# Optimization experiments

Measured on AMD Instinct MI355X. Metric: run time of the kernel, lower is better.

The kernel has to match this reference:

```python
import jax, jax.numpy as jnp
from jax import lax
import numpy as np

D_MODEL = 1024
BATCH = 16
SEQ = 256
DEPTH = 4
DEC_BATCH = 4
DEC_SEQ = 1024
PAST_LEN = 256

GRID_W = 64
N_MIXERS = 3
N_MLA = (DEPTH + 2) // N_MIXERS
N_CONV = (DEPTH + 1) // N_MIXERS
N_SSD = DEPTH // N_MIXERS

MLA_HEADS = 16
QK_NOPE = 64
QK_ROPE = 32
QK_DIM = QK_NOPE + QK_ROPE
V_HEAD = 64
Q_LORA = 384
KV_LORA = 256
ROPE_AXIS = QK_ROPE // 2
ROPE_BASE = 10000.0
Q_BLOCK = 128

CONV_WIDTH = 31

SSD_INNER = 2 * D_MODEL
SSD_HEADDIM = 64
SSD_HEADS = SSD_INNER // SSD_HEADDIM
SSD_GROUPS = 4
SSD_STATE = 128
SSD_CONV = 5
SSD_CONV_DIM = SSD_INNER + 2 * SSD_GROUPS * SSD_STATE
SSD_IN_DIM = SSD_INNER + SSD_CONV_DIM + 2 * SSD_HEADS
CHUNK = 128

FFN_HIDDEN = ((8 * D_MODEL + 3 * 256 - 1) // (3 * 256)) * 256
EPS = 1e-6


def rmsnorm(x, g):
    x32 = x.astype(jnp.float32)
    y = x32 * lax.rsqrt(jnp.mean(x32 * x32, axis=-1, keepdims=True) + EPS)
    return (y * g.astype(jnp.float32)).astype(x.dtype)


def layernorm(x, g, b):
    x32 = x.astype(jnp.float32)
    xc = x32 - jnp.mean(x32, axis=-1, keepdims=True)
    y = xc * lax.rsqrt(jnp.mean(xc * xc, axis=-1, keepdims=True) + EPS)
    return (y * g.astype(jnp.float32) + b.astype(jnp.float32)).astype(x.dtype)


def adaln(cond, w, b):
    return jnp.split(jax.nn.silu(cond) @ w + b, 6, axis=-1)


def modulate(h, shift, scale):
    return h * (1 + scale) + shift


def swiglu(h, w_in, w_out):
    a, u = jnp.split(h @ w_in, 2, axis=-1)
    return (jax.nn.silu(a) * u) @ w_out


def axial_angles(n_tok):
    rows = n_tok // GRID_W
    row = jnp.repeat(jnp.arange(rows, dtype=jnp.float32), GRID_W)
    col = jnp.tile(jnp.arange(GRID_W, dtype=jnp.float32), rows)
    inv = ROPE_BASE ** (-jnp.arange(0, ROPE_AXIS, 2, dtype=jnp.float32) / ROPE_AXIS)
    return row[:, None] * inv, col[:, None] * inv


def rotate_half(x, ang):
    m = ang.shape[-1]
    cos = jnp.cos(ang)[:, None, :].astype(x.dtype)
    sin = jnp.sin(ang)[:, None, :].astype(x.dtype)
    x1, x2 = x[..., :m], x[..., m:]
    return jnp.concatenate([x1 * cos - x2 * sin, x2 * cos + x1 * sin], axis=-1)


def axial_rope(x, ang_r, ang_c):
    pe = x[..., QK_NOPE:]
    return jnp.concatenate([x[..., :QK_NOPE], rotate_half(pe[..., :ROPE_AXIS], ang_r),
                            rotate_half(pe[..., ROPE_AXIS:], ang_c)], axis=-1)


def attention(q, k, v):
    b, tq, h, dk = q.shape
    scale = dk ** -0.5
    qb = q.reshape(b, tq // Q_BLOCK, Q_BLOCK, h, dk).transpose(1, 0, 2, 3, 4)

    def block(qi):
        s = jnp.einsum('bqhd,bkhd->bhqk', qi, k).astype(jnp.float32) * scale
        p = jax.nn.softmax(s, axis=-1).astype(v.dtype)
        return jnp.einsum('bhqk,bkhd->bqhd', p, v)

    o = lax.map(block, qb)
    return o.transpose(1, 0, 2, 3, 4).reshape(b, tq, h, v.shape[-1])


def mla_queries(h, w_dq, g_q, w_uq, g_qn):
    b, t, _ = h.shape
    q = (rmsnorm(h @ w_dq, g_q) @ w_uq).reshape(b, t, MLA_HEADS, QK_DIM)
    return rmsnorm(q, g_qn)


def mla_kv_latent(h, w_dkv, g_kv):
    kv = h @ w_dkv
    return rmsnorm(kv[..., :KV_LORA], g_kv), kv[..., KV_LORA:]


def mla_keys_values(ckv, kpe, w_ukv, g_kn):
    b, s, _ = ckv.shape
    kv = (ckv @ w_ukv).reshape(b, s, MLA_HEADS, QK_NOPE + V_HEAD)
    k_pe = jnp.broadcast_to(kpe[:, :, None, :], (b, s, MLA_HEADS, QK_ROPE))
    k = jnp.concatenate([kv[..., :QK_NOPE], k_pe], axis=-1)
    return rmsnorm(k, g_kn), kv[..., QK_NOPE:]


def mla_output(q, k, v, w_o):
    b, t = q.shape[:2]
    return attention(q, k, v).reshape(b, t, MLA_HEADS * V_HEAD) @ w_o


def mla_context(h, w_dq, g_q, w_uq, w_dkv, g_kv, w_ukv, g_qn, g_kn, w_o):
    q = mla_queries(h, w_dq, g_q, w_uq, g_qn)
    ckv, kpe = mla_kv_latent(h, w_dkv, g_kv)
    k, v = mla_keys_values(ckv, kpe, w_ukv, g_kn)
    return mla_output(q, k, v, w_o), ckv, kpe


def mla_latent(h, ckv_ctx, kpe_ctx, ang_r, ang_c, w_dq, g_q, w_uq, w_dkv, g_kv, w_ukv, g_qn, g_kn, w_o):
    q = axial_rope(mla_queries(h, w_dq, g_q, w_uq, g_qn), ang_r, ang_c)
    ckv, kpe = mla_kv_latent(h, w_dkv, g_kv)
    k_l, v_l = mla_keys_values(ckv, kpe, w_ukv, g_kn)
    k_l = axial_rope(k_l, ang_r, ang_c)
    k_c, v_c = mla_keys_values(ckv_ctx, kpe_ctx, w_ukv, g_kn)
    k = jnp.concatenate([k_c, k_l], axis=1)
    v = jnp.concatenate([v_c, v_l], axis=1)
    return mla_output(q, k, v, w_o)


def depthwise_conv(x, w, b):
    pad = (w.shape[0] - 1) // 2
    y = lax.conv_general_dilated(x, w[:, None, :], window_strides=(1,), padding=[(pad, pad)],
                                 dimension_numbers=('NWC', 'WIO', 'NWC'),
                                 feature_group_count=x.shape[-1])
    return y + b


def conv_module(h, w_pw1, b_pw1, w_dw, b_dw, g_ln, b_ln, w_pw2, b_pw2):
    a, g = jnp.split(h @ w_pw1 + b_pw1, 2, axis=-1)
    u = a * jax.nn.sigmoid(g)
    u = jax.nn.silu(layernorm(depthwise_conv(u, w_dw, b_dw), g_ln, b_ln))
    return u @ w_pw2 + b_pw2


def ssd_scan(x, dt, a, bm, cm, d_skip, h0):
    f32 = jnp.float32
    b, L, H, P = x.shape
    G, N = bm.shape[-2:]
    R = H // G
    nc = L // CHUNK
    xr = x.astype(f32).reshape(b, nc, CHUNK, G, R, P)
    dtr = dt.reshape(b, nc, CHUNK, G, R)
    br = bm.astype(f32).reshape(b, nc, CHUNK, G, N)
    cr = cm.astype(f32).reshape(b, nc, CHUNK, G, N)
    a_cum = jnp.cumsum(dtr * a.reshape(G, R), axis=2)
    xdt = xr * dtr[..., None]
    ac = jnp.moveaxis(a_cum, 2, -1)
    seg = ac[..., :, None] - ac[..., None, :]
    lower = jnp.tril(jnp.ones((CHUNK, CHUNK), dtype=bool))
    lmat = jnp.exp(jnp.where(lower, seg, -jnp.inf))
    cb = jnp.einsum('bcign,bcjgn->bcgij', cr, br)
    y_diag = jnp.einsum('bcgrij,bcjgrp->bcigrp', cb[:, :, :, None] * lmat, xdt)
    decay_in = jnp.exp(a_cum[:, :, -1:] - a_cum)
    states = jnp.einsum('bcjgn,bcjgrp->bcgrpn', br, xdt * decay_in[..., None])
    chunk_decay = jnp.exp(a_cum[:, :, -1])

    def step(hc, inp):
        st, dec = inp
        return hc * dec[..., None, None] + st, hc

    h_fin, h_prev = lax.scan(step, h0.astype(f32).reshape(b, G, R, P, N),
                             (jnp.moveaxis(states, 1, 0), jnp.moveaxis(chunk_decay, 1, 0)))
    h_prev = jnp.moveaxis(h_prev, 0, 1)
    y_off = jnp.einsum('bcign,bcgrpn->bcigrp', cr, h_prev) * jnp.exp(a_cum)[..., None]
    y = y_diag + y_off + xr * d_skip.astype(f32).reshape(G, R)[..., None]
    return y.reshape(b, L, H, P).astype(x.dtype), h_fin.reshape(b, H, P, N).astype(x.dtype)


def ssd_mixer(h, h0, w_in, w_conv, b_conv, dt_bias, a_log, d_skip, g_norm, w_out):
    b, t, _ = h.shape
    zxbcdt = h @ w_in
    z = zxbcdt[..., :SSD_INNER]
    xbc = jax.nn.silu(depthwise_conv(zxbcdt[..., SSD_INNER:SSD_INNER + SSD_CONV_DIM], w_conv, b_conv))
    dt_raw = zxbcdt[..., SSD_INNER + SSD_CONV_DIM:].reshape(b, t, 2, SSD_HEADS).astype(jnp.float32)
    gn = SSD_GROUPS * SSD_STATE
    x = xbc[..., :SSD_INNER].reshape(b, t, SSD_HEADS, SSD_HEADDIM)
    bm = xbc[..., SSD_INNER:SSD_INNER + gn].reshape(b, t, SSD_GROUPS, SSD_STATE)
    cm = xbc[..., SSD_INNER + gn:].reshape(b, t, SSD_GROUPS, SSD_STATE)
    dt = jax.nn.softplus(dt_raw + dt_bias.astype(jnp.float32))
    a = -jnp.exp(a_log.astype(jnp.float32))
    flip = lambda u: jnp.flip(u, axis=1)
    y_f, s_f = ssd_scan(x, dt[:, :, 0], a[0], bm, cm, d_skip[0], h0[:, 0])
    y_b, s_b = ssd_scan(flip(x), flip(dt[:, :, 1]), a[1], flip(bm), flip(cm), d_skip[1], h0[:, 1])
    y = (y_f + flip(y_b)).reshape(b, t, SSD_INNER)
    yz = (y * jax.nn.silu(z)).reshape(b, t, SSD_GROUPS, SSD_INNER // SSD_GROUPS)
    y = rmsnorm(yz, g_norm.reshape(SSD_GROUPS, SSD_INNER // SSD_GROUPS)).reshape(b, t, SSD_INNER)
    return y @ w_out, jnp.stack([s_f, s_b], axis=1)


def setup_inputs(seed: int = 0) -> dict:
    key = jax.random.key(seed)
    ks = iter(jax.random.split(key, 48))
    f32 = jnp.float32
    D = D_MODEL

    def nrm(shape, scale=1.0):
        return jax.random.normal(next(ks), shape, f32) * scale

    def gain(shape):
        return 1.0 + nrm(shape, 0.05)

    dt0 = jnp.exp(jax.random.uniform(next(ks), (N_SSD, 2, SSD_HEADS), f32,
                                     minval=np.log(0.001), maxval=np.log(0.1)))
    return {
        'x_prompt': nrm((BATCH, SEQ, D)),
        'x_sample': nrm((DEC_BATCH, DEC_SEQ, D)),
        'cache_ckv': nrm((DEC_BATCH, N_MLA, PAST_LEN, KV_LORA)),
        'cache_kpe': nrm((DEC_BATCH, N_MLA, PAST_LEN, QK_ROPE)),
        'state_ssm': nrm((DEC_BATCH, N_SSD, 2, SSD_HEADS, SSD_HEADDIM, SSD_STATE), 0.1),
        'c': nrm((DEC_BATCH, D)),
        'c_ctx': nrm((D,)),
        'w_ada': nrm((DEPTH, D, 6 * D), 0.5 * D ** -0.5),
        'b_ada': nrm((DEPTH, 6 * D), 0.02),
        'g_norm1': gain((DEPTH, D)),
        'g_norm2': gain((DEPTH, D)),
        'mla_w_dq': nrm((N_MLA, D, Q_LORA), D ** -0.5),
        'mla_g_q': gain((N_MLA, Q_LORA)),
        'mla_w_uq': nrm((N_MLA, Q_LORA, MLA_HEADS * QK_DIM), Q_LORA ** -0.5),
        'mla_w_dkv': nrm((N_MLA, D, KV_LORA + QK_ROPE), D ** -0.5),
        'mla_g_kv': gain((N_MLA, KV_LORA)),
        'mla_w_ukv': nrm((N_MLA, KV_LORA, MLA_HEADS * (QK_NOPE + V_HEAD)), KV_LORA ** -0.5),
        'mla_g_qn': gain((N_MLA, QK_DIM)),
        'mla_g_kn': gain((N_MLA, QK_DIM)),
        'mla_w_o': nrm((N_MLA, MLA_HEADS * V_HEAD, D), (MLA_HEADS * V_HEAD) ** -0.5),
        'cv_w_pw1': nrm((N_CONV, D, 2 * D), D ** -0.5),
        'cv_b_pw1': nrm((N_CONV, 2 * D), 0.02),
        'cv_w_dw': nrm((N_CONV, CONV_WIDTH, D), CONV_WIDTH ** -0.5),
        'cv_b_dw': nrm((N_CONV, D), 0.02),
        'cv_g_ln': gain((N_CONV, D)),
# ... rest of the reference not shown
```

## Files before the change

kernel.hip:

```cpp
#include <hip/hip_runtime.h>
#include <cstdint>
#include <cstdio>

constexpr int DM = 1024, T = 8192, TP = 4096;
constexpr int NCTX = 1024;
constexpr int QL = 384, KVL = 256, ROPE = 32, NOPE = 64, QKD = 96, VH = 64, NH = 16;
constexpr int FFH = 2816;
constexpr int SSI = 2048, SSH = 32, SSP = 64, SSN = 128, SSG = 4, SSCD = 3072, SSIN = 5184;
constexpr float EPS = 1e-6f;
constexpr size_t OUT_YP = 0, OUT_CKV = 8388608, OUT_KPE = 10485760, OUT_SSM = 10747904;

__device__ __forceinline__ int cond_of_row(int r) { return r < TP ? 0 : 1 + ((r - TP) >> 10); }
__device__ __forceinline__ void row_pos(int r, int& t, int& L) { if (r < TP) { t = r & 255; L = 256; } else { t = (r - TP) & 1023; L = 1024; } }
__device__ __forceinline__ float softplus_f(float x) { return fmaxf(x, 0.f) + log1pf(expf(-fabsf(x))); }

__device__ __forceinline__ float rope_inv(int i) { return i == 0 ? 1.f : i == 1 ? 0.31622776601683794f : i == 2 ? 0.1f : i == 3 ? 0.031622776601683794f : i == 4 ? 0.01f : i == 5 ? 0.0031622776601683794f : i == 6 ? 0.001f : 0.00031622776601683794f; }

__device__ __forceinline__ int olane() { int l; asm volatile("v_mbcnt_lo_u32_b32 %0, -1, 0\n\tv_mbcnt_hi_u32_b32 %0, -1, %0" : "=v"(l)); return l; }
__device__ __forceinline__ int obid() { int b = blockIdx.x; asm volatile("" : "+s"(b)); return b; }
namespace pg8 {
#define PG8_LAS __attribute__((address_space(3)))
typedef unsigned short bf16_t;
typedef short bf16x8 __attribute__((ext_vector_type(8)));
typedef float f32x4 __attribute__((ext_vector_type(4)));
typedef unsigned u32x4 __attribute__((ext_vector_type(4)));
constexpr int BM = 256, BK = 64, HALF = 128, HTB = HALF * BK * 2  , STAGE_BYTES = 8 * HTB, NXCD = 8, WGM = 8;

__host__ __device__ __forceinline__ int lds_byte(int r, int c) { const int st = (r >> 4) * 2 + (c >> 5), rr = r & 15, cc = c & 31, ob = rr * 64 + cc * 2; return st * 1024 + (ob ^ (((ob >> 9) & 1) << 5)); }
__host__ __device__ __forceinline__ void stage_rc(int b, int& R, int& C) { const int st = b / 1024, sb = b % 1024, swz = sb ^ (((sb >> 9) & 1) << 5); R = (st >> 1) * 16 + swz / 64; C = (st & 1) * 32 + (swz % 64) / 2; }
__host__ __device__ __forceinline__ int perm32(int rho) { const int n = rho >> 4, i = rho & 15; return 8 * (i >> 2) + 4 * n + (i & 3); }

struct Unit { int pm, pn; };
struct Gemm { const bf16_t* A; const bf16_t* Bt; int M, N, K; };

struct StaticOrder {
    int nM, nN, nwg, G, c;
    __host__ __device__ void init(int M, int N, int G_, int c_) { nM = M / BM; nN = N / BM; nwg = nM * nN; G = G_; c = c_; }
    __host__ __device__ bool next(int i, Unit& u) const {
        const long L = (long)i * G + c; if (L >= nwg) return false;
        int wgid = (int)L; { const int q = nwg / NXCD, r = nwg % NXCD, xcd = wgid % NXCD, off = wgid / NXCD; wgid = (xcd < r ? xcd * (q + 1) : r * (q + 1) + (xcd - r) * q) + off; }
        const int nig = WGM * nN, gid = wgid / nig, fm = gid * WGM, gsz = (nM - fm) < WGM ? (nM - fm) : WGM;
        u.pm = fm + ((wgid % nig) % gsz); u.pn = (wgid % nig) / gsz; return true;
    }
    __device__ __forceinline__ void a_ready(const Unit&) const {}
    __device__ __forceinline__ void done(const Unit&) const {}
};
__device__ __forceinline__ unsigned cvt_pk_bf16(float lo, float hi) { unsigned r; asm volatile("v_cvt_pk_bf16_f32 %0, %1, %2" : "=v"(r) : "v"(lo), "v"(hi)); return r; }
typedef unsigned u32x2 __attribute__((ext_vector_type(2)));
#define PG8_GAS __attribute__((address_space(1)))
__device__ __forceinline__ void st16(void* p, u32x4 v) { *(PG8_GAS u32x4*)p = v; }
__device__ __forceinline__ void st16f(void* p, f32x4 v) { *(PG8_GAS f32x4*)p = v; }
__device__ __forceinline__ void st8(void* p, u32x2 v) { *(PG8_GAS u32x2*)p = v; }
__device__ __forceinline__ f32x4 ld16f(const float* p) { return *(const PG8_GAS f32x4*)p; }
__device__ __forceinline__ float ld4f(const float* p) { return *(const PG8_GAS float*)p; }
__device__ __forceinline__ float fast_sigmoid(float x) { return __builtin_amdgcn_rcpf(1.f + __builtin_amdgcn_exp2f(-1.4426950408889634f * x)); }
__device__ __forceinline__ unsigned cvt_pk_bf16_p(float lo, float hi) { unsigned r; asm("v_cvt_pk_bf16_f32 %0, %1, %2" : "=v"(r) : "v"(lo), "v"(hi)); return r; }
template <int MODE> __device__ __forceinline__ void glu8(const f32x4 a0, const f32x4 g0, const f32x4 a1, const f32x4 g1, f32x4& o0, f32x4& o1) {
    const f32x4 t0 = (MODE == 0 ? a0 : g0) * -1.4426950408889634f, t1 = (MODE == 0 ? a1 : g1) * -1.4426950408889634f;
    f32x4 e0, e1, r0, r1;
#pragma unroll
    for (int j = 0; j < 4; ++j) { e0[j] = __builtin_amdgcn_exp2f(t0[j]); e1[j] = __builtin_amdgcn_exp2f(t1[j]); }
    const f32x4 d0 = e0 + 1.f, d1 = e1 + 1.f;
#pragma unroll
    for (int j = 0; j < 4; ++j) { r0[j] = __builtin_amdgcn_rcpf(d0[j]); r1[j] = __builtin_amdgcn_rcpf(d1[j]); }
    if (MODE == 0) { o0 = a0 * g0 * r0; o1 = a1 * g1 * r1; } else { o0 = a0 * r0; o1 = a1 * r1; }
}

constexpr int SW_LD = 5632;
__device__ __forceinline__ int cond_of_pm(int pm) { return pm < 16 ? 0 : 1 + ((pm - 16) >> 2); }
__device__ __forceinline__ void stage_rstat_sw(const float* rstat, const float* sw, const Unit& u, int slot, int wid, int lane, PG8_LAS unsigned char* tabs) {
    PG8_LAS unsigned char* tab = tabs + slot * 2048;
    if (wid < 4) __builtin_amdgcn_global_load_lds((const unsigned*)(rstat + u.pm * BM + wid * 64 + lane), (PG8_LAS unsigned*)(tab + wid * 256), 4, 0, 0);
    else __builtin_amdgcn_global_load_lds((const unsigned*)(sw + (size_t)cond_of_pm(u.pm) * SW_LD + u.pn * BM + (wid - 4) * 64 + lane), (PG8_LAS unsigned*)(tab + 1024 + (wid - 4) * 256), 4, 0, 0);
}
template <int NBJ> struct EpiF32 {
    static constexpr bool PERM = false, AFTER_DRAIN = false, STAGE_IN = false;
    float* C; int ldc; const float* rstat; const float* sw;
    __device__ __forceinline__ void operator()(const f32x4 (&acc)[2][2][4][2], const Unit& u, int wr_, int wc_, int fr_, int fq_, const PG8_LAS unsigned char* tab) const {
        const int t_ = olane(), wr = wr_, wc = wc_, fr = t_ & 15, fq = t_ >> 4; (void)fr_; (void)fq_; (void)tab;
        const int row0 = u.pm * BM + wr * 64 + fr, col0 = u.pn * (HALF * NBJ) + wc * 32 + 4 * fq;
#pragma unroll
        for (int ai = 0; ai < 2; ++ai)
#pragma unroll
            for (int m = 0; m < 4; ++m) { float* rowp = C + (size_t)(row0 + ai * HALF + m * 16) * ldc + col0;
                const float rs = rstat ? __builtin_amdgcn_rsqf(ld4f(rstat + row0 + ai * HALF + m * 16) * (1.f / 1024) + 1e-6f) : 1.f; const float* swp = sw ? sw + (size_t)cond_of_pm(u.pm) * SW_LD + col0 : nullptr;
#pragma unroll
                for (int bj = 0; bj < NBJ; ++bj)
#pragma unroll
                    for (int n = 0; n < 2; ++n) { f32x4 v = acc[ai][bj][m][n] * rs; if (swp) v += ld16f(swp + bj * HALF + n * 16); st16f(rowp + bj * HALF + n * 16, v); } }
    }
};
struct EpiBf16P {
    static constexpr bool PERM = true, AFTER_DRAIN = false, STAGE_IN = false;
    bf16_t* O; int ldc;
    __device__ __forceinline__ void operator()(const f32x4 (&acc)[2][2][4][2], const Unit& u, int wr_, int wc_, int fr_, int fq_, const PG8_LAS unsigned char* tab) const {
        const int t_ = olane(), wr = wr_, wc = wc_, fr = t_ & 15, fq = t_ >> 4; (void)fr_; (void)fq_; (void)tab;
        const int row0 = u.pm * BM + wr * 64 + fr, col0 = u.pn * BM + wc * 32 + 8 * fq;
#pragma unroll
        for (int ai = 0; ai < 2; ++ai)
#pragma unroll
            for (int m = 0; m < 4; ++m) { bf16_t* rowp = O + (size_t)(row0 + ai * HALF + m * 16) * ldc + col0;
#pragma unroll
                for (int bj = 0; bj < 2; ++bj) { const f32x4 v0 = acc[ai][bj][m][0], v1 = acc[ai][bj][m][1]; u32x4 w;
                    w.x = cvt_pk_bf16(v0[0], v0[1]); w.y = cvt_pk_bf16(v0[2], v0[3]); w.z = cvt_pk_bf16(v1[0], v1[1]); w.w = cvt_pk_bf16(v1[2], v1[3]);
                    st16(rowp + bj * HALF, w); } }
    }
};
struct EpiSsdIn {
    static constexpr bool PERM = true, AFTER_DRAIN = false, STAGE_IN = true;
    bf16_t* Z; bf16_t* XP; float* DT; const float* rstat; const float* sw;
    __device__ __forceinline__ void stage_in(const Unit& u, int slot, int wid, int lane, PG8_LAS unsigned char* tabs) const { stage_rstat_sw(rstat, sw, u, slot, wid, lane, tabs); }
    __device__ __forceinline__ void operator()(const f32x4 (&acc)[2][2][4][2], const Unit& u, int wr_, int wc_, int fr_, int fq_, const PG8_LAS unsigned char* tab) const {
        const int t_ = olane(), wr = wr_, wc = wc_, fr = t_ & 15, fq = t_ >> 4; (void)fr_; (void)fq_;
        const int row0 = u.pm * BM + wr * 64 + fr;
        const PG8_LAS float* trs = (const PG8_LAS float*)tab + wr * 64 + fr; const PG8_LAS float* swp = (const PG8_LAS float*)(tab + 1024) + wc * 32 + 8 * fq;
        if (u.pn < 20) {
            bf16_t* base = u.pn < 8 ? Z : XP; const int ld = u.pn < 8 ? 2048 : 3072, colt = (u.pn < 8 ? u.pn : u.pn - 8) * BM, col0 = colt + wc * 32 + 8 * fq;
#pragma unroll
            for (int ai = 0; ai < 2; ++ai)
#pragma unroll
                for (int m = 0; m < 4; ++m) { bf16_t* rowp = base + (size_t)(row0 + ai * HALF + m * 16) * ld + col0;
                    const float rs = __builtin_amdgcn_rsqf(trs[ai * HALF + m * 16] * (1.f / 1024) + 1e-6f);
#pragma unroll
                    for (int bj = 0; bj < 2; ++bj) { const f32x4 v0 = acc[ai][bj][m][0] * rs + *(const PG8_LAS f32x4*)(swp + bj * HALF), v1 = acc[ai][bj][m][1] * rs + *(const PG8_LAS f32x4*)(swp + bj * HALF + 4); u32x4 w;
                        w.x = cvt_pk_bf16(v0[0], v0[1]); w.y = cvt_pk_bf16(v0[2], v0[3]); w.z = cvt_pk_bf16(v1[0], v1[1]); w.w = cvt_pk_bf16(v1[2], v1[3]);
                        st16(rowp + bj * HALF, w); } }
        } else if (wc < 2) {
#pragma unroll
            for (int ai = 0; ai < 2; ++ai)
#pragma unroll
                for (int m = 0; m < 4; ++m) { float* rp = DT + (size_t)(row0 + ai * HALF + m * 16) * 64 + wc * 32 + 8 * fq;
                    const float rs = __builtin_amdgcn_rsqf(trs[ai * HALF + m * 16] * (1.f / 1024) + 1e-6f);
                    st16f(rp, acc[ai][0][m][0] * rs + *(const PG8_LAS f32x4*)swp); st16f(rp + 4, acc[ai][0][m][1] * rs + *(const PG8_LAS f32x4*)(swp + 4)); }
        }
    }
};
template <int MODE> struct EpiGlu {
    static constexpr bool PERM = false, AFTER_DRAIN = false, STAGE_IN = true;
    bf16_t* O; int ldo; const float* bias; int H; const float* rstat; const float* sw;
    __device__ __forceinline__ void stage_in(const Unit& u, int slot, int wid, int lane, PG8_LAS unsigned char* tabs) const { stage_rstat_sw(rstat, sw, u, slot, wid, lane, tabs); }
    __device__ __forceinline__ void operator()(const f32x4 (&acc)[2][2][4][2], const Unit& u, int wr_, int wc_, int fr_, int fq_, const PG8_LAS unsigned char* tab) const {
        const int t_ = olane(), wr = wr_, wc = wc_, fr = t_ & 15, fq = t_ >> 4; (void)fr_; (void)fq_;
        const int row0 = u.pm * BM + wr * 64 + fr;
        float rs[2][4];
#pragma unroll
        for (int ai = 0; ai < 2; ++ai)
#pragma unroll
            for (int m = 0; m < 4; ++m) rs[ai][m] = ((const PG8_LAS float*)tab)[ai * HALF + wr * 64 + m * 16 + fr];
#pragma unroll
        for (int ai = 0; ai < 2; ++ai)
#pragma unroll
            for (int m = 0; m < 4; ++m) rs[ai][m] = __builtin_amdgcn_rsqf(rs[ai][m] * (1.f / 1024) + 1e-6f);
        const unsigned ldb = (unsigned)ldo * 2u;
        unsigned char* Ob = (unsigned char*)O;
        const int f0 = 128 * u.pn + 32 * wc + 8 * fq;
        f32x4 ba[2], bu[2];
#pragma unroll
        for (int bj = 0; bj < 2; ++bj) {
            ba[bj] = (f32x4){0.f, 0.f, 0.f, 0.f}; bu[bj] = ba[bj];
            if (MODE == 1) { ba[bj] = ld16f(bias + f0 + 4 * bj); bu[bj] = ld16f(bias + H + f0 + 4 * bj); }
            const PG8_LAS float* swp = (const PG8_LAS float*)(tab + 1024) + bj * HALF + wc * 32 + 4 * fq; ba[bj] += *(const PG8_LAS f32x4*)swp; bu[bj] += *(const PG8_LAS f32x4*)(swp + 16);
        }
        const unsigned ob = (unsigned)row0 * ldb + (unsigned)f0 * 2u;
#pragma unroll
        for (int ai = 0; ai < 2; ++ai)
#pragma unroll
            for (int m = 0; m < 4; ++m) {
                const f32x4 a0 = acc[ai][0][m][0] * rs[ai][m] + ba[0], g0 = acc[ai][0][m][1] * rs[ai][m] + bu[0];
                const f32x4 a1 = acc[ai][1][m][0] * rs[ai][m] + ba[1], g1 = acc[ai][1][m][1] * rs[ai][m] + bu[1];
                f32x4 o0, o1; glu8<MODE>(a0, g0, a1, g1, o0, o1);
                u32x4 w; w.x = cvt_pk_bf16_p(o0[0], o0[1]); w.y = cvt_pk_bf16_p(o0[2], o0[3]); w.z = cvt_pk_bf16_p(o1[0], o1[1]); w.w = cvt_pk_bf16_p(o1[2], o1[3]);
                st16(Ob + (size_t)(ob + (unsigned)(ai * HALF + m * 16) * ldb), w); }
// ... 153 lines not shown
            PG8_LDB(B1, 0, 1); PG8_STAGE(PG8_SB(0, 0), b2, voffB);
            PG8_BAR; PG8_WAIT_L(0); PG8_MMA(0, 1, At, B1); PG8_BAR;
            PG8_LDA(At, 0, 1); PG8_STAGE(PG8_SA(0, 0), a2, voffA);
            PG8_BAR; PG8_WAIT_L(0); PG8_MMA(1, 0, At, B0); PG8_BAR; PG8_SCHED;
            PG8_STAGE(PG8_SB(0, 1), b2 + hstep, voffB);
            PG8_WAIT_V(6); PG8_BAR; PG8_MMA(1, 1, At, B1); PG8_BAR;
            PG8_LDB(B0, 1, 0); PG8_SCHED; PG8_LDA(At, 1, 0); PG8_STAGE(PG8_SA(0, 1), a2 + hstep, voffA);
            PG8_WAIT_L(8); PG8_BAR; PG8_WAIT_L(0); PG8_MMA(0, 0, At, B0); PG8_BAR; PG8_SCHED;
            PG8_LDB(B1, 1, 1); PG8_STAGE(PG8_SB(1, 0), b3, voffB);
            PG8_BAR; PG8_WAIT_L(0); PG8_MMA(0, 1, At, B1); PG8_BAR;
            PG8_LDA(At, 1, 1); PG8_STAGE(PG8_SA(1, 0), a3, voffA);
            PG8_BAR; PG8_WAIT_L(0); PG8_MMA(1, 0, At, B0); PG8_BAR; PG8_SCHED;
            PG8_STAGE(PG8_SB(1, 1), b3 + hstep, voffB);
            PG8_WAIT_V(6); PG8_BAR; PG8_MMA(1, 1, At, B1); PG8_BAR;
            }
        }
        if constexpr (ALIGN_EPI) { if (wr == 0) PG8_BAR; }
        if constexpr (!Epi::AFTER_DRAIN) { E(acc, cur, wr, wc, fr, fq, lds + STAGE_BYTES + (ui & 1) * 2048); S.done(cur); }
        if (!has_next) break;
#pragma unroll
        for (int a = 0; a < 2; ++a)
#pragma unroll
            for (int b = 0; b < 2; ++b)
#pragma unroll
                for (int m = 0; m < 4; ++m)
#pragma unroll
                    for (int n = 0; n < 2; ++n) acc[a][b][m][n] = (f32x4){0.f, 0.f, 0.f, 0.f};
        cur = nxt; cA = nA; cB = nB; ++ui;
        if constexpr (ALIGN_EPI) { if (wr == 1) PG8_BAR; }
    }
    PG8_WAIT_V(0);
    if constexpr (!ALIGN_EPI) { if (wr == 0) PG8_BAR; }
    PG8_BAR;
    if constexpr (Epi::AFTER_DRAIN) { E.fused(acc, cur, wr, wc, fr, fq, lds, wid, lane); S.done(cur); }
#undef PG8_SA
#undef PG8_SB
#undef PG8_STAGE
#undef PG8_LDA
#undef PG8_LDB
#undef PG8_MMA
#undef PG8_WAIT_V
#undef PG8_WAIT_L
#undef PG8_BAR
#undef PG8_SCHED
}
}
constexpr int NWAVES = 8, NTHR = 512;
constexpr size_t MiB = 1u << 20;
constexpr size_t WS_CTL = 0, CTL_ZERO_BYTES = 1 * MiB;
constexpr size_t WS_MODS = 256 * 1024;
constexpr size_t WS_STAT = 768 * 1024;
constexpr size_t WS_SW = 372 * MiB, WS_GT = 374 * MiB;
constexpr size_t WS_ROPE = 1 * MiB;
constexpr size_t WS_W = 2 * MiB;
constexpr size_t W_MLA = WS_W, MLA_WB = 5898240;
constexpr size_t MW_CAT = 0, MW_UQ = 1572864, MW_UKV = 2752512, MW_O = 3801088;
constexpr size_t W_CV1 = WS_W + 2 * MLA_WB, W_CV2 = W_CV1 + 4 * MiB;
constexpr size_t W_SSI = W_CV2 + 2 * MiB, W_SSO = W_SSI + 11010048;
constexpr size_t W_FF = W_SSO + 4 * MiB, FF_WB = 17301504, FW_IN = 0, FW_OUT = 11534336;
static_assert(W_FF + 4 * FF_WB <= 102 * MiB, "weights region");
constexpr size_t WS_H = 102 * MiB;
constexpr size_t WS_CKV = 118 * MiB, CKV_B = (size_t)(T + NCTX) * KVL * 2;
constexpr size_t WS_AR = 128 * MiB;
constexpr size_t A_LAT = WS_AR, A_QN = A_LAT + 24 * MiB, A_QRAW = A_QN + 6 * MiB, A_KVRAW = A_QRAW + 24 * MiB, A_QB = A_KVRAW + 36 * MiB, A_KB = A_QB + 24 * MiB, A_AO = A_KB + 27 * MiB;
constexpr size_t A_U = WS_AR, A_V = A_U + 16 * MiB;
constexpr size_t A_Z = WS_AR, A_XPRE = A_Z + 32 * MiB, A_DTRAW = A_XPRE + 48 * MiB, A_XBC = A_DTRAW + 2 * MiB, A_DT = A_XBC + 48 * MiB, A_Y = A_DT + 2 * MiB, A_YN = A_XPRE, A_ACUM = A_Y + 64 * MiB;
constexpr size_t A_ACT = WS_AR + 200 * MiB;
static_assert(A_AO + 16 * MiB <= A_ACT && A_ACUM + 2 * MiB <= A_ACT && A_ACT + 44 * MiB <= 384 * MiB, "arena map");
constexpr int CW_BAR = 4096;
constexpr int LDS_BYTES = 163840, RING_BYTES = 131072, MISC_OFF = 163840 - 256, PTAB_OFF_C = MISC_OFF - 512;

#define GAS __attribute__((address_space(1)))
#define LAS __attribute__((address_space(3)))
typedef unsigned short bf16;
typedef unsigned v4u __attribute__((ext_vector_type(4)));
typedef unsigned v2u __attribute__((ext_vector_type(2)));
typedef float v4f __attribute__((ext_vector_type(4)));
typedef float v2f __attribute__((ext_vector_type(2)));
typedef GAS unsigned gu32;
#define LDS_WAIT() asm volatile("s_waitcnt lgkmcnt(0)" ::: "memory")
#define LDS_BARRIER() do { asm volatile("s_waitcnt lgkmcnt(0)" ::: "memory"); __builtin_amdgcn_s_barrier(); asm volatile("" ::: "memory"); } while (0)
#define VM_WAIT() asm volatile("s_waitcnt vmcnt(0)" ::: "memory")
__device__ __forceinline__ unsigned f2bf(float f) { unsigned u = __builtin_bit_cast(unsigned, f); return (u + 0x7fffu + ((u >> 16) & 1u)) >> 16; }
__device__ __forceinline__ unsigned pk2(float lo, float hi) { return f2bf(lo) | (f2bf(hi) << 16); }
__device__ __forceinline__ float bflo(unsigned u) { return __builtin_bit_cast(float, u << 16); }
__device__ __forceinline__ float bfhi(unsigned u) { return __builtin_bit_cast(float, u & 0xffff0000u); }
__device__ __forceinline__ float bf2f(bf16 b) { return __builtin_bit_cast(float, (unsigned)b << 16); }

#define XB_TMO      128
#define XB_XCNT(j)  (256  + 64 * (j))
#define XB_XSUB(j)  (1280 + 64 * (j))
#define XB_XGEN(j)  (2304 + 64 * (j))
#define XB_TOP      3328
#define XB_TOPGEN   3392
#define XCD_BAR_WORDS 3456
#define XB_SPIN_CAP (1u << 18)

__device__ __forceinline__ unsigned xb_ld(unsigned* p)              { return __hip_atomic_load(p, __ATOMIC_RELAXED, __HIP_MEMORY_SCOPE_AGENT); }
__device__ __forceinline__ unsigned xb_add(unsigned* p, unsigned v) { return __hip_atomic_fetch_add(p, v, __ATOMIC_RELAXED, __HIP_MEMORY_SCOPE_AGENT); }
__device__ __forceinline__ unsigned xb_xcc_id() { return (unsigned)__builtin_amdgcn_s_getreg((3 << 11) | 20) & 0xFu; }
#define XB_SPIN(cond, bar) do { unsigned _sp = 0; while (cond) { __builtin_amdgcn_s_sleep(1); \
    if ((++_sp & 255u) == 0u) { if (xb_ld(&(bar)[XB_TMO])) break; if (_sp > XB_SPIN_CAP) { atomicAdd(&(bar)[XB_TMO], 1u); break; } } } } while (0)

struct XcdBarrier {
    unsigned* bar; unsigned x;
    volatile LAS unsigned* st;
};

__device__ __forceinline__ XcdBarrier xcd_barrier_post(unsigned* bar, volatile LAS unsigned* st) {
    XcdBarrier b; b.bar = bar; b.x = xb_xcc_id(); b.st = st;
    if (threadIdx.x == 0) (void)xb_add(&bar[XB_XCNT(b.x)], 1u);
    return b;
}
__device__ __forceinline__ void xcd_barrier_complete(unsigned* bar, unsigned x, unsigned& nloc, unsigned& nx) {
    const unsigned G = gridDim.x * gridDim.y * gridDim.z;
    unsigned sum, cnt, mine, sp = 0u;
    for (;;) {
        sum = 0u; cnt = 0u; mine = 0u;
#pragma unroll
        for (unsigned j = 0; j < 16; ++j) { const unsigned c = xb_ld(&bar[XB_XCNT(j)]); sum += c; cnt += (c > 0u) ? 1u : 0u; mine = (j == x) ? c : mine; }
        if (sum == G) break;
        __builtin_amdgcn_s_sleep(1);
        if ((++sp & 255u) == 0u) { if (xb_ld(&bar[XB_TMO])) break; if (sp > XB_SPIN_CAP) { atomicAdd(&bar[XB_TMO], 1u); break; } }
    }
    nloc = mine > 0u ? mine : 1u; nx = cnt > 0u ? cnt : 1u;
}

__device__ __forceinline__ void xcd_barrier(const XcdBarrier& b) {
    asm volatile("s_waitcnt vmcnt(0)" ::: "memory");
    __syncthreads();
    if (threadIdx.x == 0) {
        unsigned* bar = b.bar;
        __builtin_amdgcn_s_waitcnt(0);
        unsigned nloc = b.st[0], nx = b.st[1];
        if (nloc == 0u) { xcd_barrier_complete(bar, b.x, nloc, nx); b.st[0] = nloc; b.st[1] = nx; }
        const unsigned old = xb_add(&bar[XB_XSUB(b.x)], 1u);
        const unsigned gen = old / nloc;
        if (old + 1u == (gen + 1u) * nloc) {
            __builtin_amdgcn_fence(__ATOMIC_RELEASE, "agent");
            asm volatile("s_waitcnt vmcnt(0)" ::: "memory");
            const unsigned og = xb_add(&bar[XB_TOP], 1u);
            const unsigned tg = og / nx;
            if (og + 1u == (tg + 1u) * nx) xb_add(&bar[XB_TOPGEN], 1u);
            else XB_SPIN(xb_ld(&bar[XB_TOPGEN]) == tg, bar);
            __builtin_amdgcn_fence(__ATOMIC_ACQUIRE, "agent");
            xb_add(&bar[XB_XGEN(b.x)], 1u);
            asm volatile("s_waitcnt vmcnt(0)" ::: "memory");
        } else {
            XB_SPIN(xb_ld(&bar[XB_XGEN(b.x)]) == gen, bar);
            __builtin_amdgcn_fence(__ATOMIC_ACQUIRE, "agent");
            asm volatile("s_waitcnt vmcnt(0)" ::: "memory");
        }
    }
    __syncthreads();
}

struct Frame {
    LAS unsigned char* lds; int tid, lane, wave, vcu, G, gw, NGW, bx;
    volatile LAS unsigned* PT;
};
constexpr int PT_OUT = 38, PT_WS = 39;
__device__ __forceinline__ const float* ldp(volatile LAS unsigned* PT, int k) {
    const unsigned lo = __builtin_amdgcn_readfirstlane(PT[2 * k]), hi = __builtin_amdgcn_readfirstlane(PT[2 * k + 1]);
    return (const float*)(((unsigned long long)hi << 32) | lo);
}
#define INP(k) ldp(F.PT, (k))
#define WSP ((unsigned char*)ldp(F.PT, PT_WS))
// ... 181 lines not shown
        else if (i4 < 4 * NR1 + NR2) { n = i4 - 4 * NR1; s = 2; Wt = (const bf16*)(ws + W_CV1); }
        else if (i4 < 4 * NR1 + NR2 + NR4) { n = i4 - 4 * NR1 - NR2; s = 4; Wt = (const bf16*)(ws + W_SSI); }
        else { n = i4 - 4 * NR1 - NR2 - NR4; s = 6; Wt = (const bf16*)(ws + W_MLA + MLA_WB + MW_CAT); }
        const int layer = s >> 1, shoff = (s & 1) ? 3072 : 0;
        v4u wr[4][2];
#pragma unroll
        for (int r = 0; r < 4; ++r) { wr[r][0] = *(const GAS v4u*)(Wt + (size_t)(n + r) * 1024 + 16 * F.lane); wr[r][1] = *(const GAS v4u*)(Wt + (size_t)(n + r) * 1024 + 16 * F.lane + 8); }
        float acc[4][5];
#pragma unroll
        for (int r = 0; r < 4; ++r)
#pragma unroll
            for (int c = 0; c < 5; ++c) acc[r][c] = 0.f;
#pragma unroll
        for (int c = 0; c < 5; ++c) { const float* sp = mods + ((size_t)layer * 5 + c) * 6144 + shoff + 16 * F.lane;
            const v4f s0 = *(const GAS v4f*)sp, s1 = *(const GAS v4f*)(sp + 4), s2 = *(const GAS v4f*)(sp + 8), s3 = *(const GAS v4f*)(sp + 12);
#pragma unroll
            for (int r = 0; r < 4; ++r) { const v4u a = wr[r][0], b2 = wr[r][1];
                acc[r][c] = (s0.x * bflo(a.x) + s0.y * bfhi(a.x) + s0.z * bflo(a.y) + s0.w * bfhi(a.y)) + (s1.x * bflo(a.z) + s1.y * bfhi(a.z) + s1.z * bflo(a.w) + s1.w * bfhi(a.w))
                          + (s2.x * bflo(b2.x) + s2.y * bfhi(b2.x) + s2.z * bflo(b2.y) + s2.w * bfhi(b2.y)) + (s3.x * bflo(b2.z) + s3.y * bfhi(b2.z) + s3.z * bflo(b2.w) + s3.w * bfhi(b2.w)); } }
#pragma unroll
        for (int o = 1; o < 64; o <<= 1) {
#pragma unroll
            for (int r = 0; r < 4; ++r)
#pragma unroll
                for (int c = 0; c < 5; ++c) acc[r][c] += shx(acc[r][c], F.lane, o); }
        if (F.lane < 20) { const int r = F.lane / 5, c = F.lane % 5; float v = 0.f;
#pragma unroll
            for (int rr = 0; rr < 4; ++rr)
#pragma unroll
                for (int cc = 0; cc < 5; ++cc) v = (rr == r && cc == c) ? acc[rr][cc] : v;
            SWb[((size_t)s * 5 + c) * 5632 + n + r] = v; }
    }
}
__device__ __forceinline__ void rp_mla_fin2(Frame& F, const bf16* qraw, const bf16* kvraw, const float* lat, const float* ckpe_j, const float* gqn, const float* gkn, const float* tab, bf16* Q, bf16* K) {
    for (int idx = F.bx * NTHR + F.tid; idx < T * 32; idx += F.G * NTHR) {
        const int row = idx >> 5, hd = (idx >> 1) & 15, hf = idx & 1; const bool latent = row >= TP; const int tl = (row - TP) & 1023;
        float v[48]; float ss = 0.f;
#pragma unroll
        for (int i = 0; i < 6; ++i) ld8(qraw + (size_t)row * 1536 + hd * 96 + hf * 48 + 8 * i, v + 8 * i);
#pragma unroll
        for (int d = 0; d < 48; ++d) ss += v[d] * v[d];
        ss += shx(ss, F.lane, 1);
        const float r = rsqrtf(ss * (1.f / 96) + EPS) * QSCALE;
#pragma unroll
        for (int d = 0; d < 48; ++d) v[d] = v[d] * r * gqn[hf * 48 + d];
        if (latent && hf) rope32_tab(v + 16, tl, tab);
#pragma unroll
        for (int i = 0; i < 6; ++i) st8(Q + ((size_t)row * 16 + hd) * 96 + hf * 48 + 8 * i, v + 8 * i);
    }
    asm volatile("" ::: "memory");
    for (int idx = F.bx * NTHR + F.tid; idx < (T + NCTX) * 32; idx += F.G * NTHR) {
        const int row = idx >> 5, hd = (idx >> 1) & 15, hf = idx & 1; const bool latent = row >= TP && row < T; const int tl = (row - TP) & 1023;
        float v[48]; float ss = 0.f;
        if (hf == 0) {
#pragma unroll
            for (int i = 0; i < 6; ++i) ld8(kvraw + (size_t)row * 2048 + hd * 128 + 8 * i, v + 8 * i);
        } else {
#pragma unroll
            for (int i = 0; i < 2; ++i) ld8(kvraw + (size_t)row * 2048 + hd * 128 + 48 + 8 * i, v + 8 * i);
            const float* kp = row < T ? lat + (size_t)row * 768 + 640 : ckpe_j + ((size_t)((row - T) >> 8) * 2 * 256 + ((row - T) & 255)) * 32;
#pragma unroll
            for (int i = 0; i < 8; ++i) { const v4f p4 = *(const GAS v4f*)(kp + 4 * i); v[16 + 4 * i] = p4.x; v[17 + 4 * i] = p4.y; v[18 + 4 * i] = p4.z; v[19 + 4 * i] = p4.w; }
        }
#pragma unroll
        for (int d = 0; d < 48; ++d) ss += v[d] * v[d];
        ss += shx(ss, F.lane, 1);
        const float r = rsqrtf(ss * (1.f / 96) + EPS);
#pragma unroll
        for (int d = 0; d < 48; ++d) v[d] = v[d] * r * gkn[hf * 48 + d];
        if (latent && hf) rope32_tab(v + 16, tl, tab);
#pragma unroll
        for (int i = 0; i < 6; ++i) st8(K + ((size_t)row * 16 + hd) * 96 + hf * 48 + 8 * i, v + 8 * i);
    }
}
__device__ __forceinline__ void rp_dwconv(Frame& F, const bf16* u, const float* wdw, const float* bdw, const float* gln, const float* bln, bf16* vout) {
    LAS float* red = (LAS float*)F.lds;
    const int c = 2 * F.tid;
    for (int it = F.vcu; it < T / 16; it += F.G) {
        const int row0 = 16 * it; int t0, L; row_pos(row0, t0, L);
        v2f w[31];
#pragma unroll
        for (int k = 0; k < 31; ++k) w[k] = *(const GAS v2f*)(wdw + k * 1024 + c);
        const v2f bb = *(const GAS v2f*)(bdw + c);
        float y0[16], y1[16];
#pragma unroll
        for (int r = 0; r < 16; ++r) { y0[r] = bb.x; y1[r] = bb.y; }
#pragma unroll
        for (int rr = 0; rr < 46; ++rr) {
            const int tt = t0 - 15 + rr; unsigned pk = 0u;
            if (tt >= 0 && tt < L) pk = *(const GAS unsigned*)(u + (size_t)(row0 - 15 + rr) * 1024 + c);
            const float u0 = bflo(pk), u1 = bfhi(pk);
#pragma unroll
            for (int k = 0; k < 31; ++k) { const int r = rr - k; if (r >= 0 && r < 16) { y0[r] += u0 * w[k].x; y1[r] += u1 * w[k].y; } }
        }
        float s[16];
#pragma unroll
        for (int r = 0; r < 16; ++r) s[r] = y0[r] + y1[r];
#pragma unroll
        for (int o = 1; o < 64; o <<= 1) {
#pragma unroll
            for (int r = 0; r < 16; ++r) s[r] += shx(s[r], F.lane, o); }
        __syncthreads();
        if (F.lane < 16) { float v = s[0];
#pragma unroll
            for (int r = 1; r < 16; ++r) v = F.lane == r ? s[r] : v;
            red[F.wave * 16 + F.lane] = v; }
        __syncthreads();
        float mean[16];
#pragma unroll
        for (int r = 0; r < 16; ++r) { float m = 0.f;
#pragma unroll
            for (int wv = 0; wv < 8; ++wv) m += red[wv * 16 + r];
            mean[r] = m * (1.f / 1024); }
#pragma unroll
        for (int r = 0; r < 16; ++r) { y0[r] -= mean[r]; y1[r] -= mean[r]; s[r] = y0[r] * y0[r] + y1[r] * y1[r]; }
#pragma unroll
        for (int o = 1; o < 64; o <<= 1) {
#pragma unroll
            for (int r = 0; r < 16; ++r) s[r] += shx(s[r], F.lane, o); }
        __syncthreads();
        if (F.lane < 16) { float v = s[0];
#pragma unroll
            for (int r = 1; r < 16; ++r) v = F.lane == r ? s[r] : v;
            red[F.wave * 16 + F.lane] = v; }
        __syncthreads();
        const v2f gg = *(const GAS v2f*)(gln + c), bl = *(const GAS v2f*)(bln + c);
#pragma unroll
        for (int r = 0; r < 16; ++r) { float q = 0.f;
#pragma unroll
            for (int wv = 0; wv < 8; ++wv) q += red[wv * 16 + r];
            const float rs = rsqrtf(q * (1.f / 1024) + EPS);
            const float z0 = y0[r] * rs * gg.x + bl.x, z1 = y1[r] * rs * gg.y + bl.y;
            *(GAS unsigned*)(vout + (size_t)(row0 + r) * 1024 + c) = pk2(z0 / (1.f + __expf(-z0)), z1 / (1.f + __expf(-z1))); }
    }
    __syncthreads();
}
__device__ __forceinline__ void rp_ssd_conv(Frame& F, const bf16* xpre, const float* dtraw, const float* wc, const float* bc, const float* dtb, const float* alog, bf16* xbc, float* dt, float* acum) {
    for (int idx = F.bx * NTHR + F.tid; idx < (T / 32) * 384; idx += F.G * NTHR) {
        const int seg = idx / 384, cg = idx - seg * 384, c0 = 8 * cg, row0 = 32 * seg; int t0, L; row_pos(row0, t0, L);
        float w[5][8], bias[8];
#pragma unroll
        for (int k = 0; k < 5; ++k) { const v4f a = *(const GAS v4f*)(wc + k * 3072 + c0), b2 = *(const GAS v4f*)(wc + k * 3072 + c0 + 4);
            w[k][0] = a.x; w[k][1] = a.y; w[k][2] = a.z; w[k][3] = a.w; w[k][4] = b2.x; w[k][5] = b2.y; w[k][6] = b2.z; w[k][7] = b2.w; }
        { const v4f a = *(const GAS v4f*)(bc + c0), b2 = *(const GAS v4f*)(bc + c0 + 4); bias[0] = a.x; bias[1] = a.y; bias[2] = a.z; bias[3] = a.w; bias[4] = b2.x; bias[5] = b2.y; bias[6] = b2.z; bias[7] = b2.w; }
        float win[5][8];
#pragma unroll
        for (int k = 0; k < 4; ++k) { const int tt = t0 + k - 2;
            if (tt >= 0 && tt < L) ld8(xpre + (size_t)(row0 + k - 2) * 3072 + c0, win[k + 1]);
            else {
#pragma unroll
                for (int i = 0; i < 8; ++i) win[k + 1][i] = 0.f; } }
#pragma unroll 4
        for (int r = 0; r < 32; ++r) {
#pragma unroll
            for (int k = 0; k < 4; ++k)
#pragma unroll
                for (int i = 0; i < 8; ++i) win[k][i] = win[k + 1][i];
            const int tt = t0 + r + 2;
            if (tt < L) ld8(xpre + (size_t)(row0 + r + 2) * 3072 + c0, win[4]);
            else {
#pragma unroll
                for (int i = 0; i < 8; ++i) win[4][i] = 0.f; }
            float a[8];
#pragma unroll
            for (int i = 0; i < 8; ++i) { float v = bias[i];
#pragma unroll
                for (int k = 0; k < 5; ++k) v += win[k][i] * w[k][i];
                a[i] = v / (1.f + __expf(-v)); }
            st8(xbc + (size_t)(row0 + r) * 3072 + c0, a);
        }
    }
    for (int it = F.gw; it < 64 * 64; it += F.NGW) {
        const int ch = it >> 6, e = it & 63, dir = e >> 5, row0 = 128 * ch, lane = F.lane;
        const float aa = -expf(alog[e]), bb = dtb[e];
        const int i0 = dir == 0 ? lane : 127 - lane, i1 = dir == 0 ? lane + 64 : 63 - lane;
        const float d0 = softplus_f(dtraw[(size_t)(row0 + i0) * 64 + e] + bb), d1 = softplus_f(dtraw[(size_t)(row0 + i1) * 64 + e] + bb);
        float s0 = d0 * aa, s1 = d1 * aa;
// ... 362 lines not shown
```

Baseline: 1.712 ms.

## Hoist epilogue loads, use hardware bf16 pack, batch depthwise-conv loads

The fp32 GEMM epilogue is split into a template on whether normalisation is present, and all rstat and shift loads are issued up front before any math. pk2 now uses the hardware v_cvt_pk_bf16_f32 instruction instead of software rounding, and cvt_pk_bf16 drops volatile so the compiler can schedule it. The depthwise conv loads all 46 input rows into registers first, with clamped addresses and no branches, then accumulates with packed v2f FMAs. The goal is more memory-level parallelism and fewer ALU ops, at the cost of higher register pressure in the conv loop.

New measurement: 1.675 ms. 2.1% less time.

```diff
diff --git a/kernel.hip b/kernel.hip
--- a/kernel.hip
+++ b/kernel.hip
@@ -45,7 +45,7 @@
     __device__ __forceinline__ void a_ready(const Unit&) const {}
     __device__ __forceinline__ void done(const Unit&) const {}
 };
-__device__ __forceinline__ unsigned cvt_pk_bf16(float lo, float hi) { unsigned r; asm volatile("v_cvt_pk_bf16_f32 %0, %1, %2" : "=v"(r) : "v"(lo), "v"(hi)); return r; }
+__device__ __forceinline__ unsigned cvt_pk_bf16(float lo, float hi) { unsigned r; asm("v_cvt_pk_bf16_f32 %0, %1, %2" : "=v"(r) : "v"(lo), "v"(hi)); return r; }
 typedef unsigned u32x2 __attribute__((ext_vector_type(2)));
 #define PG8_GAS __attribute__((address_space(1)))
 __device__ __forceinline__ void st16(void* p, u32x4 v) { *(PG8_GAS u32x4*)p = v; }
@@ -76,18 +76,36 @@
 template <int NBJ> struct EpiF32 {
     static constexpr bool PERM = false, AFTER_DRAIN = false, STAGE_IN = false;
     float* C; int ldc; const float* rstat; const float* sw;
+    template <bool HN> __device__ __forceinline__ void body(const f32x4 (&acc)[2][2][4][2], const Unit& u, int wr, int wc) const {
+        const int t_ = olane(), fr = t_ & 15, fq = t_ >> 4;
+        const int row0 = u.pm * BM + wr * 64 + fr, col0 = u.pn * (HALF * NBJ) + wc * 32 + 4 * fq;
+        float rs[2][4]; f32x4 s4[NBJ][2];
+#pragma unroll
+        for (int ai = 0; ai < 2; ++ai)
+#pragma unroll
+            for (int m = 0; m < 4; ++m) rs[ai][m] = HN ? ld4f(rstat + row0 + ai * HALF + m * 16) : 1.f;
+#pragma unroll
+        for (int bj = 0; bj < NBJ; ++bj)
+#pragma unroll
+            for (int n = 0; n < 2; ++n) s4[bj][n] = HN ? ld16f(sw + (size_t)cond_of_pm(u.pm) * SW_LD + col0 + bj * HALF + n * 16) : (f32x4){0.f, 0.f, 0.f, 0.f};
+        if (HN) {
+#pragma unroll
+            for (int ai = 0; ai < 2; ++ai)
+#pragma unroll
+                for (int m = 0; m < 4; ++m) rs[ai][m] = __builtin_amdgcn_rsqf(rs[ai][m] * (1.f / 1024) + 1e-6f);
+        }
+#pragma unroll
+        for (int ai = 0; ai < 2; ++ai)
+#pragma unroll
+            for (int m = 0; m < 4; ++m) { float* rowp = C + (size_t)(row0 + ai * HALF + m * 16) * ldc + col0;
+#pragma unroll
+                for (int bj = 0; bj < NBJ; ++bj)
+#pragma unroll
+                    for (int n = 0; n < 2; ++n) { f32x4 v = acc[ai][bj][m][n]; if (HN) v = v * rs[ai][m] + s4[bj][n]; st16f(rowp + bj * HALF + n * 16, v); } }
+    }
     __device__ __forceinline__ void operator()(const f32x4 (&acc)[2][2][4][2], const Unit& u, int wr_, int wc_, int fr_, int fq_, const PG8_LAS unsigned char* tab) const {
-        const int t_ = olane(), wr = wr_, wc = wc_, fr = t_ & 15, fq = t_ >> 4; (void)fr_; (void)fq_; (void)tab;
-        const int row0 = u.pm * BM + wr * 64 + fr, col0 = u.pn * (HALF * NBJ) + wc * 32 + 4 * fq;
-#pragma unroll
-        for (int ai = 0; ai < 2; ++ai)
-#pragma unroll
-            for (int m = 0; m < 4; ++m) { float* rowp = C + (size_t)(row0 + ai * HALF + m * 16) * ldc + col0;
-                const float rs = rstat ? __builtin_amdgcn_rsqf(ld4f(rstat + row0 + ai * HALF + m * 16) * (1.f / 1024) + 1e-6f) : 1.f; const float* swp = sw ? sw + (size_t)cond_of_pm(u.pm) * SW_LD + col0 : nullptr;
-#pragma unroll
-                for (int bj = 0; bj < NBJ; ++bj)
-#pragma unroll
-                    for (int n = 0; n < 2; ++n) { f32x4 v = acc[ai][bj][m][n] * rs; if (swp) v += ld16f(swp + bj * HALF + n * 16); st16f(rowp + bj * HALF + n * 16, v); } }
+        (void)fr_; (void)fq_; (void)tab;
+        if (rstat) body<true>(acc, u, wr_, wc_); else body<false>(acc, u, wr_, wc_);
     }
 };
 struct EpiBf16P {
@@ -407,7 +425,7 @@
 #define LDS_BARRIER() do { asm volatile("s_waitcnt lgkmcnt(0)" ::: "memory"); __builtin_amdgcn_s_barrier(); asm volatile("" ::: "memory"); } while (0)
 #define VM_WAIT() asm volatile("s_waitcnt vmcnt(0)" ::: "memory")
 __device__ __forceinline__ unsigned f2bf(float f) { unsigned u = __builtin_bit_cast(unsigned, f); return (u + 0x7fffu + ((u >> 16) & 1u)) >> 16; }
-__device__ __forceinline__ unsigned pk2(float lo, float hi) { return f2bf(lo) | (f2bf(hi) << 16); }
+__device__ __forceinline__ unsigned pk2(float lo, float hi) { unsigned r; asm("v_cvt_pk_bf16_f32 %0, %1, %2" : "=v"(r) : "v"(lo), "v"(hi)); return r; }
 __device__ __forceinline__ float bflo(unsigned u) { return __builtin_bit_cast(float, u << 16); }
 __device__ __forceinline__ float bfhi(unsigned u) { return __builtin_bit_cast(float, u & 0xffff0000u); }
 __device__ __forceinline__ float bf2f(bf16 b) { return __builtin_bit_cast(float, (unsigned)b << 16); }
@@ -755,17 +773,22 @@
 #pragma unroll
         for (int k = 0; k < 31; ++k) w[k] = *(const GAS v2f*)(wdw + k * 1024 + c);
         const v2f bb = *(const GAS v2f*)(bdw + c);
+        unsigned pk[46];
+#pragma unroll
+        for (int rr = 0; rr < 46; ++rr) { const int tt = t0 - 15 + rr; const bool ok = tt >= 0 && tt < L;
+            pk[rr] = *(const GAS unsigned*)(u + (size_t)(ok ? row0 - 15 + rr : row0) * 1024 + c); pk[rr] = ok ? pk[rr] : 0u; }
+        v2f yy[16];
+#pragma unroll
+        for (int r = 0; r < 16; ++r) yy[r] = bb;
+#pragma unroll
+        for (int rr = 0; rr < 46; ++rr) {
+            const v2f x = (v2f){bflo(pk[rr]), bfhi(pk[rr])};
+#pragma unroll
+            for (int r = 0; r < 16; ++r) { const int k = rr - r; if (k >= 0 && k < 31) yy[r] += x * w[k]; }
+        }
         float y0[16], y1[16];
 #pragma unroll
-        for (int r = 0; r < 16; ++r) { y0[r] = bb.x; y1[r] = bb.y; }
-#pragma unroll
-        for (int rr = 0; rr < 46; ++rr) {
-            const int tt = t0 - 15 + rr; unsigned pk = 0u;
-            if (tt >= 0 && tt < L) pk = *(const GAS unsigned*)(u + (size_t)(row0 - 15 + rr) * 1024 + c);
-            const float u0 = bflo(pk), u1 = bfhi(pk);
-#pragma unroll
-            for (int k = 0; k < 31; ++k) { const int r = rr - k; if (r >= 0 && r < 16) { y0[r] += u0 * w[k].x; y1[r] += u1 * w[k].y; } }
-        }
+        for (int r = 0; r < 16; ++r) { y0[r] = yy[r].x; y1[r] = yy[r].y; }
         float s[16];
 #pragma unroll
         for (int r = 0; r < 16; ++r) s[r] = y0[r] + y1[r];
```
